# Optimization experiments

Hardware: AMD Instinct MI355X
Metric: run time of the kernel (lower is better)

The kernel has to match this reference:

```python
import math
import jax
import jax.numpy as jnp
from jax import lax
import numpy as np

D_MODEL = 1024
BATCH = 4
SEQ = 4096
DEPTH = 4

GRID_W = 64
CTX_LEN = 256
N_MIXERS = 4
N_MOD = 9
D_FF = 2816
EPS = 1e-6
ROPE_BASE = 10000.0
ROPE_DIM = 64
Q_BLOCK = 128
NEG_INF = -1e30

MLA_HEADS = 8
MLA_Q_RANK = 512
MLA_KV_RANK = 256
MLA_NOPE = 128
MLA_ROPE = ROPE_DIM
MLA_V = 128

SWA_Q_HEADS = 16
SWA_KV_HEADS = 4
SWA_GROUP = SWA_Q_HEADS // SWA_KV_HEADS
SWA_HEAD_DIM = ROPE_DIM
SWA_WINDOW = 128

NA_HEADS = 16
NA_HEAD_DIM = D_MODEL // NA_HEADS
NA_KH = 8
NA_KW = 16

DIFF_HEADS = 8
DIFF_HEAD_DIM = ROPE_DIM


def rms_norm(x, g):
    xf = x.astype(jnp.float32)
    y = xf * lax.rsqrt(jnp.mean(xf * xf, axis=-1, keepdims=True) + EPS)
    return (y * g.astype(jnp.float32)).astype(x.dtype)


def modulate(h, shift, scale):
    return h * (1.0 + scale) + shift


def swiglu(h, w_in, w_out):
    g, u = jnp.split(h @ w_in, 2, axis=-1)
    return (jax.nn.silu(g) * u) @ w_out


def axial_rope_tables(L, dim):
    t = jnp.arange(L, dtype=jnp.int32)
    row = (t // GRID_W).astype(jnp.float32)
    col = (t % GRID_W).astype(jnp.float32)
    n_freq = dim // 4
    inv = jnp.exp(-math.log(ROPE_BASE) * jnp.arange(n_freq, dtype=jnp.float32) / n_freq)
    ang = jnp.concatenate([row[:, None] * inv, col[:, None] * inv], axis=-1)
    return jnp.cos(ang), jnp.sin(ang)


def apply_rope(x, cos, sin):
    half = x.shape[-1] // 2
    x1 = x[..., :half].astype(jnp.float32)
    x2 = x[..., half:].astype(jnp.float32)
    return jnp.concatenate([x1 * cos - x2 * sin, x1 * sin + x2 * cos], axis=-1).astype(x.dtype)


def softmax32(s):
    return jax.nn.softmax(s.astype(jnp.float32), axis=-1)


def joint_softmax(*scores):
    sizes = [s.shape[-1] for s in scores]
    p = softmax32(jnp.concatenate([s.astype(jnp.float32) for s in scores], axis=-1))
    cuts = [int(v) for v in np.cumsum(sizes)[:-1]]
    return jnp.split(p, cuts, axis=-1)


def to_blocks(t):
    lead = t.shape[:-2]
    L, d = t.shape[-2], t.shape[-1]
    t = t.reshape(lead + (L // Q_BLOCK, Q_BLOCK, d))
    return jnp.moveaxis(t, -3, 0)


def from_blocks(t):
    t = jnp.moveaxis(t, 0, -3)
    lead = t.shape[:-3]
    nb, qb, d = t.shape[-3], t.shape[-2], t.shape[-1]
    return t.reshape(lead + (nb * qb, d))


def merge_heads(o):
    B, H, N, d = o.shape
    return o.transpose(0, 2, 1, 3).reshape(B, N, H * d)


def pv(eq, p, v):
    return jnp.einsum(eq, p.astype(v.dtype), v)


def mla_mixer(hx, hc, w_down, q_norm, kv_norm, w_uq, w_ukv, w_o, cos, sin, ctx_out):
    H = MLA_HEADS
    scale = (MLA_NOPE + MLA_ROPE) ** -0.5

    def project(h):
        B, N, _ = h.shape
        d = h @ w_down
        cq = rms_norm(d[..., :MLA_Q_RANK], q_norm)
        ckv = rms_norm(d[..., MLA_Q_RANK:MLA_Q_RANK + MLA_KV_RANK], kv_norm)
        k_rope = d[..., MLA_Q_RANK + MLA_KV_RANK:]
        q = (cq @ w_uq).reshape(B, N, H, MLA_NOPE + MLA_ROPE).transpose(0, 2, 1, 3)
        kv = (ckv @ w_ukv).reshape(B, N, H, MLA_NOPE + MLA_V).transpose(0, 2, 1, 3)
        return q[..., :MLA_NOPE], q[..., MLA_NOPE:], kv[..., :MLA_NOPE], k_rope, kv[..., MLA_NOPE:]

    qn_x, qr_x, kn_x, kr_x, v_x = project(hx)
    qn_c, qr_c, kn_c, kr_c, v_c = project(hc)
    qr_x_rot = apply_rope(qr_x, cos, sin)
    kr_x_rot = apply_rope(kr_x, cos, sin)

    def scores(qn, qr, kn, kr):
        s = jnp.einsum('bhqd,bhkd->bhqk', qn, kn) + jnp.einsum('bhqr,bkr->bhqk', qr, kr)
        return s.astype(jnp.float32) * scale

    def block(args):
        qn, qr_rot, qr_pl = args
        p_x, p_c = joint_softmax(scores(qn, qr_rot, kn_x, kr_x_rot), scores(qn, qr_pl, kn_c, kr_c))
        return pv('bhqk,bhkd->bhqd', p_x, v_x) + pv('bhqk,bhkd->bhqd', p_c, v_c)

    o_x = from_blocks(lax.map(block, (to_blocks(qn_x), to_blocks(qr_x_rot), to_blocks(qr_x))))
    out_x = merge_heads(o_x) @ w_o
    out_c = None
    if ctx_out:
        p = softmax32(scores(qn_c, qr_c, kn_c, kr_c))
        out_c = merge_heads(pv('bhqk,bhkd->bhqd', p, v_c)) @ w_o
    return out_x, out_c


def swa_mixer(hx, hc, w_qkv, sink, w_o, cos, sin, ctx_out):
    Hk, G, Dh = SWA_KV_HEADS, SWA_GROUP, SWA_HEAD_DIM
    scale = Dh ** -0.5

    def project(h):
        B, N, _ = h.shape
        p = h @ w_qkv
        q = p[..., :Hk * G * Dh].reshape(B, N, Hk, G, Dh).transpose(0, 2, 3, 1, 4)
        k = p[..., Hk * G * Dh:(Hk * G + Hk) * Dh].reshape(B, N, Hk, Dh).transpose(0, 2, 1, 3)
        v = p[..., (Hk * G + Hk) * Dh:].reshape(B, N, Hk, Dh).transpose(0, 2, 1, 3)
        return q, k, v

    B, L, _ = hx.shape
    C = hc.shape[1]
    q_x, k_x, v_x = project(hx)
    q_c, k_c, v_c = project(hc)
    q_x_rot = apply_rope(q_x, cos, sin)
    k_x_rot = apply_rope(k_x, cos, sin)
    pad = ((0, 0), (0, 0), (SWA_WINDOW, SWA_WINDOW), (0, 0))
    k_pad = jnp.pad(k_x_rot, pad)
    v_pad = jnp.pad(v_x, pad)
    span = Q_BLOCK + 2 * SWA_WINDOW
    qi = jnp.arange(Q_BLOCK)
    kj = jnp.arange(span)
    sink_b = sink.reshape(Hk, G)[None, :, :, None, None].astype(jnp.float32)

    def ctx_scores(q):
        return jnp.einsum('bkgqd,bkcd->bkgqc', q, k_c).astype(jnp.float32) * scale

    def block(args):
        n, q_rot, q_pl = args
        start = n * Q_BLOCK
        k_b = lax.dynamic_slice_in_dim(k_pad, start, span, axis=2)
        v_b = lax.dynamic_slice_in_dim(v_pad, start, span, axis=2)
        qpos = start + qi
        kpos = start - SWA_WINDOW + kj
        valid = ((jnp.abs(kpos[None, :] - qpos[:, None]) <= SWA_WINDOW)
                 & (kpos[None, :] >= 0) & (kpos[None, :] < L))
        s_w = jnp.einsum('bkgqd,bkjd->bkgqj', q_rot, k_b).astype(jnp.float32) * scale
        s_w = jnp.where(valid, s_w, NEG_INF)
        s_c = ctx_scores(q_pl)
        s_s = jnp.broadcast_to(sink_b, s_c.shape[:-1] + (1,))
        p_w, p_c, _ = joint_softmax(s_w, s_c, s_s)
        return pv('bkgqj,bkjd->bkgqd', p_w, v_b) + pv('bkgqc,bkcd->bkgqd', p_c, v_c)

    nb = L // Q_BLOCK
    o = from_blocks(lax.map(block, (jnp.arange(nb), to_blocks(q_x_rot), to_blocks(q_x))))
    out_x = o.transpose(0, 3, 1, 2, 4).reshape(B, L, Hk * G * Dh) @ w_o
    out_c = None
    if ctx_out:
        s_c = ctx_scores(q_c)
        s_s = jnp.broadcast_to(sink_b, s_c.shape[:-1] + (1,))
        p_c, _ = joint_softmax(s_c, s_s)
        o_c = pv('bkgqc,bkcd->bkgqd', p_c, v_c)
        out_c = o_c.transpose(0, 3, 1, 2, 4).reshape(B, C, Hk * G * Dh) @ w_o
    return out_x, out_c


def na_mixer(hx, hc, w_qkv, rpb, w_o, ctx_out):
    H, Dh = NA_HEADS, NA_HEAD_DIM
    scale = Dh ** -0.5

    def project(h):
        B, N, _ = h.shape
        p = (h @ w_qkv).reshape(B, N, 3, H, Dh).transpose(2, 0, 3, 1, 4)
        return p[0], p[1], p[2]

    B, L, _ = hx.shape
    rows = L // GRID_W
    kh = min(NA_KH, rows)
    kw = NA_KW
    q_x, k_x, v_x = project(hx)
    q_c, k_c, v_c = project(hc)
    col = jnp.arange(GRID_W)
    col_start = jnp.clip(col - kw // 2, 0, GRID_W - kw)
    key_cols = col_start[:, None] + jnp.arange(kw)[None, :]
    col_off = key_cols - col[:, None] + (NA_KW - 1)

    def block(args):
        r, q_row = args
        row_start = jnp.clip(r - kh // 2, 0, rows - kh)
        key_rows = row_start + jnp.arange(kh)
        idx = (key_rows[None, :, None] * GRID_W + key_cols[:, None, :]).reshape(-1)
        k_g = jnp.take(k_x, idx, axis=2).reshape(B, H, GRID_W, kh * kw, Dh)
        v_g = jnp.take(v_x, idx, axis=2).reshape(B, H, GRID_W, kh * kw, Dh)
        row_off = key_rows - r + (NA_KH - 1)
        bias = rpb[:, row_off[None, :, None], col_off[:, None, :]]
        bias = bias.reshape(H, GRID_W, kh * kw).astype(jnp.float32)
        s_n = jnp.einsum('bhqd,bhqkd->bhqk', q_row, k_g).astype(jnp.float32) * scale + bias[None]
        s_c = jnp.einsum('bhqd,bhcd->bhqc', q_row, k_c).astype(jnp.float32) * scale
        p_n, p_c = joint_softmax(s_n, s_c)
        return pv('bhqk,bhqkd->bhqd', p_n, v_g) + pv('bhqc,bhcd->bhqd', p_c, v_c)

    q_rows = q_x.reshape(B, H, rows, GRID_W, Dh).transpose(2, 0, 1, 3, 4)
    o = lax.map(block, (jnp.arange(rows), q_rows))
    out_x = o.transpose(1, 0, 3, 2, 4).reshape(B, L, H * Dh) @ w_o
    out_c = None
    if ctx_out:
        p = softmax32(jnp.einsum('bhqd,bhcd->bhqc', q_c, k_c).astype(jnp.float32) * scale)
        out_c = merge_heads(pv('bhqc,bhcd->bhqd', p, v_c)) @ w_o
    return out_x, out_c


def diff_mixer(hx, hc, w_qkv, lam_params, norm_g, w_o, cos, sin, lam_init, ctx_out):
    H, Dh = DIFF_HEADS, DIFF_HEAD_DIM
    scale = Dh ** -0.5

    def project(h):
        B, N, _ = h.shape
        p = h @ w_qkv
        q = p[..., :H * 2 * Dh].reshape(B, N, H, 2, Dh).transpose(0, 2, 3, 1, 4)
        k = p[..., H * 2 * Dh:H * 4 * Dh].reshape(B, N, H, 2, Dh).transpose(0, 2, 3, 1, 4)
        v = p[..., H * 4 * Dh:].reshape(B, N, H, 2 * Dh).transpose(0, 2, 1, 3)
        return q, k, v

    q_x, k_x, v_x = project(hx)
    q_c, k_c, v_c = project(hc)
    q_x_rot = apply_rope(q_x, cos, sin)
    k_x_rot = apply_rope(k_x, cos, sin)
    lp = lam_params.astype(jnp.float32)
    lam = jnp.exp(jnp.sum(lp[0] * lp[1])) - jnp.exp(jnp.sum(lp[2] * lp[3])) + lam_init

    def scores(q, k):
        return jnp.einsum('bhiqd,bhikd->bhiqk', q, k).astype(jnp.float32) * scale

    def block(args):
        q_rot, q_pl = args
        p_x, p_c = joint_softmax(scores(q_rot, k_x_rot), scores(q_pl, k_c))
        a_x = p_x[:, :, 0] - lam * p_x[:, :, 1]
        a_c = p_c[:, :, 0] - lam * p_c[:, :, 1]
        return pv('bhqk,bhkd->bhqd', a_x, v_x) + pv('bhqk,bhkd->bhqd', a_c, v_c)

    def finish(o):
        return merge_heads(rms_norm(o, norm_g) * (1.0 - lam_init)) @ w_o

    o_x = from_blocks(lax.map(block, (to_blocks(q_x_rot), to_blocks(q_x))))
    out_x = finish(o_x)
    out_c = None
# ... rest of the reference not shown
```

## Files before the change

### kernel.hip

```cpp
#include <hip/hip_runtime.h>
#include <hip/hip_cooperative_groups.h>
#include <cstdio>
#include <cstdint>
namespace cg = cooperative_groups;

#ifndef MK_SINGLE
#define MK_SINGLE 1
#endif
#define PROBE_DUP 0

typedef unsigned short bf16_t;
typedef short bf16x8 __attribute__((ext_vector_type(8)));
typedef short s16x4 __attribute__((ext_vector_type(4)));
typedef float f32x4 __attribute__((ext_vector_type(4)));
typedef float f32x2 __attribute__((ext_vector_type(2)));
typedef float f32x16 __attribute__((ext_vector_type(16)));
typedef unsigned u32x4 __attribute__((ext_vector_type(4)));
typedef unsigned u32x2 __attribute__((ext_vector_type(2)));
typedef __bf16 bf2_t __attribute__((ext_vector_type(2)));
#define DI __device__ __forceinline__

constexpr int MT = 17408;
constexpr int NLAT = 16384;
constexpr int DM = 1024;
constexpr int DFF = 2816;
constexpr int NTHREADS = 512;
constexpr int LDS_BYTES = 131072 + 16;
constexpr float EPSV = 1e-6f;
constexpr float LOG2E = 1.4426950408889634f;

constexpr size_t al256(size_t x) { return (x + 255) & ~(size_t)255; }
constexpr size_t OFF_BAR = 0;
constexpr size_t OFF_MODS = 16384;
constexpr size_t OFF_COS = al256(OFF_MODS + (size_t)4 * 5 * 9216 * 4);
constexpr size_t OFF_SIN = al256(OFF_COS + (size_t)4096 * 32 * 4);
constexpr size_t OFF_STATS = al256(OFF_SIN + (size_t)4096 * 32 * 4);
constexpr size_t OFF_X = al256(OFF_STATS + (size_t)MT * 16 * 4);
constexpr size_t OFF_H = al256(OFF_X + (size_t)MT * 1024 * 4);
constexpr size_t OFF_W = al256(OFF_H + (size_t)MT * 1024 * 2);
constexpr size_t W_IN = 0;
constexpr size_t W_OUT = W_IN + (size_t)8 * 5632 * 1024;
constexpr size_t W_MLA_DOWN = W_OUT + (size_t)8 * 1024 * 2816;
constexpr size_t W_MLA_UQ = W_MLA_DOWN + (size_t)1024 * 1024;
constexpr size_t W_MLA_UK = W_MLA_UQ + (size_t)1536 * 512;
constexpr size_t W_MLA_UV = W_MLA_UK + (size_t)1024 * 256;
constexpr size_t W_MLA_WO = W_MLA_UV + (size_t)1024 * 256;
constexpr size_t W_SWA_QK = W_MLA_WO + (size_t)1024 * 1024;
constexpr size_t W_SWA_V = W_SWA_QK + (size_t)1280 * 1024;
constexpr size_t W_SWA_WO = W_SWA_V + (size_t)256 * 1024;
constexpr size_t W_NA_QK = W_SWA_WO + (size_t)1024 * 1024;
constexpr size_t W_NA_V = W_NA_QK + (size_t)2048 * 1024;
constexpr size_t W_NA_WO = W_NA_V + (size_t)1024 * 1024;
constexpr size_t W_DIFF_QK = W_NA_WO + (size_t)1024 * 1024;
constexpr size_t W_DIFF_V = W_DIFF_QK + (size_t)2048 * 1024;
constexpr size_t W_DIFF_WO = W_DIFF_V + (size_t)1024 * 1024;
constexpr size_t W_TOTAL = W_DIFF_WO + (size_t)1024 * 1024;
constexpr size_t OFF_R = al256(OFF_W + W_TOTAL * 2);
constexpr size_t R_Q = 0;
constexpr size_t R_K = al256(R_Q + (size_t)MT * 2048 * 2);
constexpr size_t R_VT = al256(R_K + (size_t)MT * 1536 * 2);
constexpr size_t R_DRAW = al256(R_VT + (size_t)1024 * MT * 2);
constexpr size_t R_END = al256(R_DRAW + (size_t)MT * 1024 * 2);
// ... 81 lines not shown
            __builtin_amdgcn_fence(__ATOMIC_ACQUIRE, "agent");
            asm volatile("s_waitcnt vmcnt(0)" ::: "memory");
        }
    }
    __syncthreads();
}

constexpr int BM = 256, BK = 64, HALF = 128, HT = HALF * BK;
DI int lds_byte(int r, int c) {
    int st = (r >> 4) * 2 + (c >> 5), rr = r & 15, cc = c & 31, ob = rr * 64 + cc * 2;
    return st * 1024 + (ob ^ (((ob >> 9) & 1) << 5));
}
DI void stage_rc(int b, int& R, int& C) {
    int st = b / 1024, sb = b % 1024, swz = sb ^ (((sb >> 9) & 1) << 5);
    R = (st >> 1) * 16 + swz / 64; C = (st & 1) * 32 + (swz % 64) / 2;
}

enum { EPI_RESID = 0, EPI_RESID_ATOMIC, EPI_SWIGLU, EPI_PLAIN2, EPI_ROPE, EPI_MLA_DOWN, EPI_MLA_Q, EPI_MLA_K, EPI_VT };

struct GemmJob {
    const bf16_t* A; const bf16_t* B; int lda, ldb, M, N, K, epi;
    void* o0; void* o1; float* o2; const float* f0; const float* f1; int i0; float s0; int ksplit, row0;
};

DI void gemm_epilogue(const GemmJob& J, f32x4 (&acc)[2][2][4][2], int brow, int bcol, int wr, int wc, int fr, int fq, int ks) {
    const int epi = J.epi;
    if (epi == EPI_RESID) {
        const float* gp = J.f0 + (size_t)mod_row(brow) * 9216;
        const float cf = J.s0;
        f32x4 gv[2][2];
#pragma unroll
        for (int bj = 0; bj < 2; ++bj)
#pragma unroll
            for (int n = 0; n < 2; ++n) gv[bj][n] = *(const f32x4*)(gp + bcol + bj * HALF + wc * 32 + fq * 8 + n * 4) * cf;
#pragma unroll
        for (int ai = 0; ai < 2; ++ai) {
            f32x4 xv[4][2][2];
#pragma unroll
            for (int m = 0; m < 4; ++m) {
                const float* xp = (const float*)J.o0 + (size_t)(brow + ai * HALF + wr * 64 + m * 16 + fr) * DM + bcol + wc * 32 + fq * 8;
#pragma unroll
                for (int bj = 0; bj < 2; ++bj)
#pragma unroll
                    for (int n = 0; n < 2; ++n) xv[m][bj][n] = *(const f32x4*)(xp + bj * HALF + n * 4);
            }
            __builtin_amdgcn_sched_barrier(0);
#pragma unroll
            for (int m = 0; m < 4; ++m) {
                float* xp = (float*)J.o0 + (size_t)(brow + ai * HALF + wr * 64 + m * 16 + fr) * DM + bcol + wc * 32 + fq * 8;
#pragma unroll
                for (int bj = 0; bj < 2; ++bj)
#pragma unroll
                    for (int n = 0; n < 2; ++n) *(f32x4*)(xp + bj * HALF + n * 4) = xv[m][bj][n] + gv[bj][n] * acc[ai][bj][m][n];
            }
            __builtin_amdgcn_sched_barrier(0);
        }
        return;
    }
#pragma unroll
    for (int ai = 0; ai < 2; ++ai)
#pragma unroll
        for (int m = 0; m < 4; ++m) {
            const int row = brow + ai * HALF + wr * 64 + m * 16 + fr;
            if (epi == EPI_RESID) {
                const float* gp = J.f0 + (size_t)mod_row(row) * 9216;
                float* xp = (float*)J.o0 + (size_t)row * DM;
                const float cf = J.s0;
#pragma unroll
                for (int bj = 0; bj < 2; ++bj)
#pragma unroll
                    for (int n = 0; n < 2; ++n) {
                        const int col = bcol + bj * HALF + wc * 32 + n * 16 + fq * 4;
                        f32x4 g = *(const f32x4*)(gp + col);
                        f32x4 x = *(const f32x4*)(xp + col);
                        x += (g * cf) * acc[ai][bj][m][n];
                        *(f32x4*)(xp + col) = x;
                    }
            } else if (epi == EPI_RESID_ATOMIC) {
                const float* gp = J.f0 + (size_t)mod_row(row) * 9216;
                float* pp = J.o2 + ((size_t)ks * (MT - NLAT) + (row - NLAT)) * DM;
                const float cf = J.s0;
#pragma unroll
                for (int bj = 0; bj < 2; ++bj)
#pragma unroll
                    for (int n = 0; n < 2; ++n) {
                        const int col = bcol + bj * HALF + wc * 32 + fq * 8 + n * 4;
                        f32x4 g = *(const f32x4*)(gp + col);
                        *(f32x4*)(pp + col) = (g * cf) * acc[ai][bj][m][n];
                    }
            } else if (epi == EPI_SWIGLU) {
                bf16_t* op = (bf16_t*)J.o0 + (size_t)row * DFF + (bcol >> 1) + wc * 32 + fq * 8;
                f32x4 o0, o1;
#pragma unroll
                for (int j = 0; j < 4; ++j) { o0[j] = siluf(acc[ai][0][m][0][j]) * acc[ai][1][m][0][j]; o1[j] = siluf(acc[ai][0][m][1][j]) * acc[ai][1][m][1][j]; }
                u32x4 w; { const u32x2 a = pack4(o0), b = pack4(o1); w.x = a.x; w.y = a.y; w.z = b.x; w.w = b.y; }
                *(u32x4*)op = w;
            } else if (epi == EPI_PLAIN2) {
                bf16_t* q = (bf16_t*)J.o0 + (size_t)row * 1024;
                bf16_t* k = (bf16_t*)J.o1 + (size_t)row * 1024;
#pragma unroll
                for (int bj = 0; bj < 2; ++bj)
#pragma unroll
                    for (int n = 0; n < 2; ++n) {
                        const int col = bcol + bj * HALF + wc * 32 + n * 16 + fq * 4;
                        bf16_t* d = col < 1024 ? q + col : k + (col - 1024);
                        *(u32x2*)d = pack4(acc[ai][bj][m][n]);
                    }
            } else if (epi == EPI_ROPE) {
                const int NQH = J.i0, NKH = (J.N >> 6) - NQH;
                const bool latent = row < NLAT;
                const int pos = row & 4095;
#pragma unroll
                for (int bj = 0; bj < 2; ++bj) {
                    const int gcol = bcol + bj * HALF + wc * 32;
                    const int head64 = gcol >> 6, di = ((gcol >> 5) & 1) * 16 + fq * 4;
                    f32x4 v0 = acc[ai][bj][m][0], v1 = acc[ai][bj][m][1], r1 = v0, r2 = v1;
                    if (latent) {
                        f32x4 c4 = *(const f32x4*)(J.f0 + pos * 32 + di), s4 = *(const f32x4*)(J.f1 + pos * 32 + di);
                        r1 = v0 * c4 - v1 * s4; r2 = v0 * s4 + v1 * c4;
// ... 196 lines not shown
    const bf16_t* vt; bf16_t* ao;
    int NH; int ctx_units; float scale;
    const float* sink; const float* rpb; const float* lamp; const float* ng; float lam_init;
};

DI int crow(int i, int h) { return (i & 3) + 8 * (i >> 2) + 4 * h; }

template <int DQK, int DV, int MODE, bool PAIR>
DI void attn_phase(const AttnArgs& a, char* lds, const int tid) {
    constexpr int KW = PAIR ? 128 : DQK;
    constexpr int KST = KW * 2 + 16;
    constexpr int VST = 136;
    constexpr int KBYTES = 64 * KST, VBYTES = DV * VST, BUF = KBYTES + VBYTES;
    constexpr int QB = PAIR ? 128 : 256;
    constexpr int NQB = 4096 / QB;
    constexpr int NS = DQK / 16, NDB = DV / 32;
    constexpr int KCH = (64 * KW * 2 / 16) / NTHREADS;
    constexpr int VCH = (DV * 128 / 16) / NTHREADS;
    constexpr int NOPE = DQK - 64;
    static_assert(2 * BUF <= 120 * 1024, "lds");
    const int wave = tid >> 6, lane = tid & 63, r = lane & 31, h = lane >> 5;
    const int x32 = (lane ^ 32) << 2;
    const int wq = PAIR ? (wave & 3) : wave, gsel = PAIR ? (wave >> 2) : 0;
    const int koff = gsel * 64;
    const float cs = a.scale * LOG2E;
    float* rpbL = (float*)(lds + 122880);
    const int n_lat = 4 * a.NH * NQB;
    const int n_units = n_lat + (a.ctx_units ? 4 * a.NH : 0);
    float lam = 0.f;
    if (PAIR) {
        float p0 = a.lamp[lane] * a.lamp[64 + lane], p1 = a.lamp[128 + lane] * a.lamp[192 + lane];
        p0 = wave_sum(p0, lane); p1 = wave_sum(p1, lane);
        lam = __expf(p0) - __expf(p1) + a.lam_init;
        lam = __int_as_float(__builtin_amdgcn_readfirstlane(__float_as_int(lam)));
    }
    for (int u = blockIdx.x; u < n_units; u += gridDim.x) {
        const bool isctx = u >= n_lat;
        int b, hh, qb;
        if (!isctx) { qb = u % NQB; hh = (u / NQB) % a.NH; b = u / (NQB * a.NH); }
        else { const int v = u - n_lat; qb = 0; hh = v % a.NH; b = v / a.NH; }
        const int tokq0 = isctx ? (NLAT + b * 256) : (b * 4096 + qb * QB);
        const int tokq = tokq0 + wq * 32 + r;
        const int qhead = PAIR ? 2 * hh + gsel : hh;
        const int kvhead = (MODE == 1) ? (hh >> 2) : hh;
        const bf16_t* qp = a.q + (size_t)tokq * a.q_ts + qhead * a.q_hs;
        const bf16_t* kbase = a.k + kvhead * a.k_hs;
        const bf16_t* vbase = a.vt + (size_t)(kvhead * DV) * MT;
        int tlo = 0, thi = 0;
        if (!isctx) {
            if (MODE == 0) { tlo = 0; thi = 64; }
            else if (MODE == 1) { const int q0 = qb * QB; tlo = (q0 - 128) < 0 ? 0 : (q0 - 128) >> 6; thi = (q0 + QB + 128) >> 6; if (thi > 64) thi = 64; }
            else { const int r0 = qb * 4; int lo = r0 - 4; lo = lo < 0 ? 0 : (lo > 56 ? 56 : lo); int hi2 = r0 + 3 - 4; hi2 = hi2 < 0 ? 0 : (hi2 > 56 ? 56 : hi2); tlo = lo; thi = hi2 + 8; }
        }
        const int T = 4 + (thi - tlo);
        if (MODE == 2) {
            for (int i = tid; i < 465; i += NTHREADS) rpbL[i] = a.rpb[hh * 465 + i];
        }
        const int qpos = qb * QB + wq * 32 + r;
        const int qrow = qpos >> 6, qcol = qpos & 63;
        int cstart = qcol - 8; cstart = cstart < 0 ? 0 : (cstart > 48 ? 48 : cstart);
        int rstart = qrow - 4; rstart = rstart < 0 ? 0 : (rstart > 56 ? 56 : rstart);

        constexpr bool D2 = (KCH + VCH) <= 4;
        constexpr int NSET = D2 ? 2 : 1;
        u32x4 kreg[NSET][KCH], vreg[NSET][VCH];
        const __amdgpu_buffer_rsrc_t rs_k = __builtin_amdgcn_make_buffer_rsrc((void*)kbase, 0, 0x7fffffff, 0x00020000);
        const __amdgpu_buffer_rsrc_t rs_v = __builtin_amdgcn_make_buffer_rsrc((void*)vbase, 0, 0x7fffffff, 0x00020000);
// ... 2 lines not shown
            const int tok = tile_tok(t);
#pragma unroll
            for (int c = 0; c < KCH; ++c) { const int idx = tid + c * NTHREADS, row = idx / (KW / 8), ch = idx % (KW / 8);
                kreg[set][c] = __builtin_amdgcn_raw_buffer_load_b128(rs_k, (row * a.k_ts + ch * 8) * 2, tok * a.k_ts * 2, 0); }
#pragma unroll
            for (int c = 0; c < VCH; ++c) { const int idx = tid + c * NTHREADS, row = idx >> 3, ch = idx & 7;
                vreg[set][c] = __builtin_amdgcn_raw_buffer_load_b128(rs_v, (row * MT + ch * 8) * 2, tok * 2, 0); }
        };
        auto store_tile = [&](int buf, const int set) __attribute__((always_inline)) {
            char* kb = lds + buf * BUF; char* vb = kb + KBYTES;
#pragma unroll
            for (int c = 0; c < KCH; ++c) { const int idx = tid + c * NTHREADS, row = idx / (KW / 8), ch = idx % (KW / 8);
                *(u32x4*)(kb + row * KST + ch * 16) = kreg[set][c]; }
#pragma unroll
            for (int c = 0; c < VCH; ++c) { const int idx = tid + c * NTHREADS, row = idx >> 3, ch = idx & 7;
                u32x2 w0 = {vreg[set][c].x, vreg[set][c].y}, w1 = {vreg[set][c].z, vreg[set][c].w};
                *(u32x2*)(vb + row * VST + ch * 16) = w0; *(u32x2*)(vb + row * VST + ch * 16 + 8) = w1; }
        };
        bf16x8 qf[NS];
        auto load_q = [&](bool lat) {
#pragma unroll
            for (int s = 0; s < NS; ++s) {
                const int off = (s * 16 < NOPE) ? s * 16 : ((lat ? a.q_rot : a.q_plain) + s * 16 - NOPE);
                qf[s] = *(const bf16x8*)(qp + off + 8 * h);
            }
        };
        f32x16 ot[NDB];
#pragma unroll
        for (int d = 0; d < NDB; ++d)
#pragma unroll
            for (int i = 0; i < 16; ++i) ot[d][i] = 0.f;
        float m_run = -1e30f, l_run = 0.f;

        if constexpr (PAIR) {
            static_assert(!PAIR || 3 * BUF <= 120 * 1024, "lds ring");
            auto s_block = [&](const char* kt_l, const int kb, f32x16& stv) __attribute__((always_inline)) {
                bf16x8 kf[NS];
#pragma unroll
                for (int s = 0; s < NS; ++s) kf[s] = *(const bf16x8*)(kt_l + (32 * kb + r) * KST + (koff + 8 * h) * 2 + s * 32);
#pragma unroll
                for (int i = 0; i < 16; ++i) stv[i] = 0.f;
#pragma unroll
                for (int s = 0; s < NS; ++s) stv = __builtin_amdgcn_mfma_f32_32x32x16_bf16(kf[s], qf[s], stv, 0, 0, 0);
            };
            auto sm_pv = [&](f32x16& stv, const char* vt_l, const int kb) __attribute__((always_inline)) {
                s16x4 vlo[NDB], vhi[NDB];
#pragma unroll
                for (int d = 0; d < NDB; ++d) {
                    const char* vp = vt_l + (32 * d + r) * VST + (32 * kb + 4 * h) * 2;
                    vlo[d] = *(const s16x4*)vp; vhi[d] = *(const s16x4*)(vp + 16);
                }
                float mx = -3e38f;
#pragma unroll
                for (int i = 0; i < 16; ++i) mx = fmaxf(mx, stv[i]);
                mx *= cs;
                mx = fmaxf(mx, bperm(mx, x32));
                const float m_new = fmaxf(m_run, mx);
                if (__any(m_new > m_run)) {
                    const float alpha = fexp2(m_run - m_new);
                    l_run *= alpha;
#pragma unroll
                    for (int d = 0; d < NDB; ++d)
#pragma unroll
                        for (int i = 0; i < 16; ++i) ot[d][i] *= alpha;
                }
                m_run = m_new;
                float rs = 0.f;
#pragma unroll
                for (int i = 0; i < 16; ++i) { const float p = fexp2(__builtin_fmaf(stv[i], cs, -m_new)); stv[i] = p; rs += p; }
                l_run += rs;
#pragma unroll
                for (int s2 = 0; s2 < 2; ++s2) {
                    u32x4 pw;
                    pw.x = pack2(stv[8 * s2 + 0], stv[8 * s2 + 1]); pw.y = pack2(stv[8 * s2 + 2], stv[8 * s2 + 3]);
                    pw.z = pack2(stv[8 * s2 + 4], stv[8 * s2 + 5]); pw.w = pack2(stv[8 * s2 + 6], stv[8 * s2 + 7]);
                    const bf16x8 pf = __builtin_bit_cast(bf16x8, pw);
#pragma unroll
                    for (int d = 0; d < NDB; ++d) {
                        const bf16x8 vf = __builtin_shufflevector(vlo[d], vhi[d], 0, 1, 2, 3, 4, 5, 6, 7);
                        ot[d] = __builtin_amdgcn_mfma_f32_32x32x16_bf16(vf, pf, ot[d], 0, 0, 0);
                    }
                    if (s2 == 0) {
#pragma unroll
                        for (int d = 0; d < NDB; ++d) {
                            const char* vp = vt_l + (32 * d + r) * VST + (32 * kb + 16 + 4 * h) * 2;
                            vlo[d] = *(const s16x4*)vp; vhi[d] = *(const s16x4*)(vp + 16);
                        }
                    }
                }
            };
            load_tile(0, 0); store_tile(0, 0);
            load_tile(1, 1); store_tile(1, 1);
            load_q(false);
            __syncthreads();
            load_tile(2, 0);
            f32x16 st_cur, st_n;
            s_block(lds, 0, st_cur);
            auto pbody = [&](const int t, const int PAR, const bool RELOAD) __attribute__((always_inline)) {
                load_tile(t + 3 < T ? t + 3 : T - 1, PAR ^ 1);
                const char* kt_l = lds + (t % 3) * BUF;
                const char* vt_l = kt_l + KBYTES;
                s_block(kt_l, 1, st_n);
                sm_pv(st_cur, vt_l, 0);
#pragma unroll
                for (int i = 0; i < 16; ++i) st_cur[i] = st_n[i];
                if (RELOAD) load_q(true);
                s_block(lds + ((t + 1) % 3) * BUF, 0, st_n);
                sm_pv(st_cur, vt_l, 1);
#pragma unroll
                for (int i = 0; i < 16; ++i) st_cur[i] = st_n[i];
                store_tile((t + 2) % 3, PAR);
                __syncthreads();
            };
            pbody(0, 0, false); pbody(1, 1, false); pbody(2, 0, false); pbody(3, 1, true);
            for (int t = 4; t < T; t += 2) { pbody(t, 0, false); pbody(t + 1, 1, false); }
        } else {
        load_tile(0, 0); store_tile(0, 0);
        if (D2) load_tile(T > 1 ? 1 : 0, 1);
        load_q(false);
        __syncthreads();
        auto tile_body = [&](const int t, const bool LAT, const int PAR) __attribute__((always_inline)) {
            if (D2) load_tile(t + 2 < T ? t + 2 : T - 1, PAR);
            else load_tile(t + 1 < T ? t + 1 : T - 1, 0);
            const char* kb_l = lds + (t & 1) * BUF; const char* vb_l = kb_l + KBYTES;
            bool skip = false;
            const int kt = tlo + t - 4;
            if (LAT) {
                if (MODE == 1) { const int ts = kt * 64, qw = qb * QB + wq * 32; skip = (ts + 63 < qw - 128) || (ts > qw + 31 + 128); }
                if (MODE == 2) { skip = (kt < rstart) || (kt >= rstart + 8); }
            }
            if (!skip) {
              if constexpr (DQK == 64) {
                constexpr int G = (NS <= 4) ? NS : 6;
                constexpr bool VBOTH = (DV == 64);
                f32x16 st[2];
#pragma unroll
                for (int i = 0; i < 16; ++i) { st[0][i] = 0.f; st[1][i] = 0.f; }
#pragma unroll
                for (int g0 = 0; g0 < NS; g0 += G) {
                    bf16x8 ka[G], kc[G];
#pragma unroll
                    for (int s = 0; s < G; ++s) {
                        ka[s] = *(const bf16x8*)(kb_l + r * KST + (koff + 8 * h) * 2 + (g0 + s) * 32);
                        kc[s] = *(const bf16x8*)(kb_l + (32 + r) * KST + (koff + 8 * h) * 2 + (g0 + s) * 32);
                    }
                    __builtin_amdgcn_sched_barrier(0);
#pragma unroll
                    for (int s = 0; s < G; ++s) {
                        st[0] = __builtin_amdgcn_mfma_f32_32x32x16_bf16(ka[s], qf[g0 + s], st[0], 0, 0, 0);
// ... 8 lines not shown
#pragma unroll
                        for (int d = 0; d < NDB; ++d) {
                            const char* vp = vb_l + (32 * d + r) * VST + (32 * kb + 16 * s2 + 4 * h) * 2;
                            vlo[kb][s2][d] = *(const s16x4*)vp; vhi[kb][s2][d] = *(const s16x4*)(vp + 16);
                        }
                __builtin_amdgcn_sched_barrier(0);
                const bool MASKED = (MODE != 0) && LAT;
                float mx = -3e38f;
                if (MASKED) {
#pragma unroll
                    for (int kb = 0; kb < 2; ++kb)
#pragma unroll
                        for (int i = 0; i < 16; ++i) {
                            float tv = st[kb][i] * cs;
                            if (MODE == 1) {
                                const int d = kt * 64 + 32 * kb + crow(i, h) - qpos; const bool valid = (d <= 128) && (d >= -128); tv = valid ? tv : -1e30f;
                            } else if (MODE == 2) {
                                const int kc2 = 32 * kb + crow(i, h);
                                const bool valid = (kc2 >= cstart) && (kc2 < cstart + 16);
                                int bi = (kt - qrow + 7) * 31 + (kc2 - qcol + 15); bi = valid ? bi : 0;
                                const float bias = rpbL[bi];
                                tv = valid ? (tv + bias * LOG2E) : -1e30f;
                            }
                            st[kb][i] = tv; mx = fmaxf(mx, tv);
                        }
                } else {
#pragma unroll
                    for (int kb = 0; kb < 2; ++kb)
#pragma unroll
                        for (int i = 0; i < 16; ++i) mx = fmaxf(mx, st[kb][i]);
                    mx *= cs;
                }
                mx = fmaxf(mx, bperm(mx, x32));
                const float m_new = fmaxf(m_run, mx);
                if (__any(m_new > m_run)) {
                    const float alpha = fexp2(m_run - m_new);
                    l_run *= alpha;
#pragma unroll
                    for (int d = 0; d < NDB; ++d)
#pragma unroll
                        for (int i = 0; i < 16; ++i) ot[d][i] *= alpha;
                }
                m_run = m_new;
                float rs = 0.f;
#pragma unroll
                for (int kb = 0; kb < 2; ++kb)
#pragma unroll
                    for (int i = 0; i < 16; ++i) {
                        const float p = MASKED ? fexp2(st[kb][i] - m_new) : fexp2(__builtin_fmaf(st[kb][i], cs, -m_new));
                        st[kb][i] = p; rs += p;
                    }
                l_run += rs;
#pragma unroll
                for (int kb = 0; kb < 2; ++kb) {
                    if (!VBOTH && kb == 1) {
#pragma unroll
                        for (int s2 = 0; s2 < 2; ++s2)
#pragma unroll
                            for (int d = 0; d < NDB; ++d) {
                                const char* vp = vb_l + (32 * d + r) * VST + (32 + 16 * s2 + 4 * h) * 2;
                                vlo[0][s2][d] = *(const s16x4*)vp; vhi[0][s2][d] = *(const s16x4*)(vp + 16);
                            }
                    }
                    const int vs = VBOTH ? kb : 0;
#pragma unroll
                    for (int s2 = 0; s2 < 2; ++s2) {
                        u32x4 pw;
                        pw.x = pack2(st[kb][8 * s2 + 0], st[kb][8 * s2 + 1]); pw.y = pack2(st[kb][8 * s2 + 2], st[kb][8 * s2 + 3]);
                        pw.z = pack2(st[kb][8 * s2 + 4], st[kb][8 * s2 + 5]); pw.w = pack2(st[kb][8 * s2 + 6], st[kb][8 * s2 + 7]);
                        const bf16x8 pf = __builtin_bit_cast(bf16x8, pw);
#pragma unroll
                        for (int d = 0; d < NDB; ++d) {
                            const bf16x8 vf = __builtin_shufflevector(vlo[vs][s2][d], vhi[vs][s2][d], 0, 1, 2, 3, 4, 5, 6, 7);
                            ot[d] = __builtin_amdgcn_mfma_f32_32x32x16_bf16(vf, pf, ot[d], 0, 0, 0);
                        }
                    }
// ... 19 lines not shown
                            const char* vp = vb_l + (32 * d + r) * VST + (32 * kb + 16 * s2 + 4 * h) * 2;
                            vlo[s2][d] = *(const s16x4*)vp; vhi[s2][d] = *(const s16x4*)(vp + 16);
                        }
                    if (kb == 0) {
                        if (PREK) {
#pragma unroll
                            for (int s = 0; s < NS; ++s) kf[s] = *(const bf16x8*)(kb_l + (32 + r) * KST + (koff + 8 * h) * 2 + s * 32);
                        }
                    }
                    __builtin_amdgcn_sched_barrier(0);
                    const bool MASKED = (MODE != 0) && LAT;
                    float mx = -3e38f;
                    if (MASKED) {
#pragma unroll
                        for (int i = 0; i < 16; ++i) {
                            float tv = st[i] * cs;
                            if (MODE == 1) {
                                const int d = kt * 64 + 32 * kb + crow(i, h) - qpos; const bool valid = (d <= 128) && (d >= -128); tv = valid ? tv : -1e30f;
                            } else if (MODE == 2) {
                                const int kc = 32 * kb + crow(i, h);
                                const bool valid = (kc >= cstart) && (kc < cstart + 16);
                                int bi = (kt - qrow + 7) * 31 + (kc - qcol + 15); bi = valid ? bi : 0;
                                const float bias = rpbL[bi];
                                tv = valid ? (tv + bias * LOG2E) : -1e30f;
                            }
                            st[i] = tv; mx = fmaxf(mx, tv);
                        }
                    } else {
#pragma unroll
                        for (int i = 0; i < 16; ++i) mx = fmaxf(mx, st[i]);
                        mx *= cs;
                    }
                    mx = fmaxf(mx, bperm(mx, x32));
                    const float m_new = fmaxf(m_run, mx);
                    if (__any(m_new > m_run)) {
                        const float alpha = fexp2(m_run - m_new);
                        l_run *= alpha;
#pragma unroll
                        for (int d = 0; d < NDB; ++d)
#pragma unroll
                            for (int i = 0; i < 16; ++i) ot[d][i] *= alpha;
                    }
                    m_run = m_new;
                    float rs = 0.f;
                    if (MASKED) {
#pragma unroll
                        for (int i = 0; i < 16; ++i) { const float p = fexp2(st[i] - m_new); st[i] = p; rs += p; }
                    } else {
#pragma unroll
                        for (int i = 0; i < 16; ++i) { const float p = fexp2(__builtin_fmaf(st[i], cs, -m_new)); st[i] = p; rs += p; }
                    }
                    l_run += rs;
#pragma unroll
                    for (int s2 = 0; s2 < 2; ++s2) {
                        u32x4 pw;
                        pw.x = pack2(st[8 * s2 + 0], st[8 * s2 + 1]); pw.y = pack2(st[8 * s2 + 2], st[8 * s2 + 3]);
                        pw.z = pack2(st[8 * s2 + 4], st[8 * s2 + 5]); pw.w = pack2(st[8 * s2 + 6], st[8 * s2 + 7]);
                        const bf16x8 pf = __builtin_bit_cast(bf16x8, pw);
#pragma unroll
                        for (int d = 0; d < NDB; ++d) {
                            const bf16x8 vf = __builtin_shufflevector(vlo[s2][d], vhi[s2][d], 0, 1, 2, 3, 4, 5, 6, 7);
                            ot[d] = __builtin_amdgcn_mfma_f32_32x32x16_bf16(vf, pf, ot[d], 0, 0, 0);
                        }
                    }
                    if (kb == 0) {
                        if (!PREK) {
#pragma unroll
                            for (int s = 0; s < NS; ++s) kf[s] = *(const bf16x8*)(kb_l + (32 + r) * KST + (koff + 8 * h) * 2 + s * 32);
                        }
                    }
                }
              }
            }
            store_tile((t + 1) & 1, D2 ? (PAR ^ 1) : 0);
            __syncthreads();
        };
        for (int t = 0; t < 4; t += 2) { tile_body(t, false, 0); tile_body(t + 1, false, 1); }
        if (T > 4) {
            load_q(true);
            for (int t = 4; t < T; t += 2) { tile_body(t, true, 0); if (t + 1 < T) tile_body(t + 1, true, 1); }
        }
        }
        float l_tot = l_run + bperm(l_run, x32);
        if (MODE == 1) l_tot += fexp2(a.sink[hh] * LOG2E - m_run);
        const float inv = 1.0f / l_tot;
        if (!PAIR) {
            bf16_t* op = a.ao + (size_t)tokq * 1024 + hh * DV;
#pragma unroll
            for (int d = 0; d < NDB; ++d)
#pragma unroll
                for (int g = 0; g < 4; ++g) {
                    f32x4 v = {ot[d][4 * g] * inv, ot[d][4 * g + 1] * inv, ot[d][4 * g + 2] * inv, ot[d][4 * g + 3] * inv};
                    *(u32x2*)(op + 32 * d + 8 * g + 4 * h) = pack4(v);
                }
        } else {
            float* ex = (float*)lds;
            if (gsel == 1) {
#pragma unroll
                for (int d = 0; d < NDB; ++d)
#pragma unroll
                    for (int i = 0; i < 16; ++i) ex[(wq * 128 + 32 * d + crow(i, h)) * 32 + r] = ot[d][i] * inv;
            }
            __syncthreads();
            if (gsel == 0) {
                float ss = 0.f;
#pragma unroll
                for (int d = 0; d < NDB; ++d)
#pragma unroll
                    for (int i = 0; i < 16; ++i) {
                        const float o1 = ex[(wq * 128 + 32 * d + crow(i, h)) * 32 + r];
                        const float v = ot[d][i] * inv - lam * o1;
                        ot[d][i] = v; ss += v * v;
                    }
                ss += bperm(ss, x32);
                const float rstd = rsqrtf(ss * (1.0f / 128.0f) + EPSV) * (1.0f - a.lam_init);
// ... 46 lines not shown
    }
}

DI void final_phase(const float* X, const float* g, float* out, const int tid) {
    const int wave = tid >> 6, lane = tid & 63;
    const int gw = blockIdx.x * 8 + wave, nw = gridDim.x * 8;
    for (int row = gw; row < NLAT; row += nw) {
        const float* xp = X + (size_t)row * DM;
        f32x4 v[4]; float ss = 0.f;
#pragma unroll
        for (int i = 0; i < 4; ++i) { v[i] = *(const f32x4*)(xp + i * 256 + lane * 4); ss += v[i][0] * v[i][0] + v[i][1] * v[i][1] + v[i][2] * v[i][2] + v[i][3] * v[i][3]; }
        ss = wave_sum(ss, lane);
        const float rstd = rsqrtf(ss * (1.0f / 1024.0f) + EPSV);
#pragma unroll
        for (int i = 0; i < 4; ++i) {
            const int col = i * 256 + lane * 4;
            f32x4 gg = *(const f32x4*)(g + col);
            *(f32x4*)(out + (size_t)row * DM + col) = (v[i] * rstd) * gg;
        }
    }
}

struct ConvJob { const float* src; int srcN, K, dstN, mode, coloff; const float* scale; size_t dst; };

DI int rope_dim(int w, int grp) { return (w < 16) ? grp * 16 + w : 32 + grp * 16 + (w - 16); }
DI int conv_perm(int mode, int coloff, int n) {
    switch (mode) {
    case 0: return coloff + n;
    case 1: { const int t = n >> 8, q = n & 255, bj = q >> 7, wcc = (q & 127) >> 5, nn = (q & 31) >> 4, i = q & 15;
              return (bj ? 2816 : 0) + t * 128 + wcc * 32 + (i >> 2) * 8 + nn * 4 + (i & 3); }
    case 2: { const int blk = n >> 6, grp = (n >> 5) & 1, w = n & 31; return coloff + blk * 64 + rope_dim(w, grp); }
    case 3: { if (n < 768) return n; if (n >= 832) return -1; const int rr = n - 768; return 768 + rope_dim(rr & 31, rr >> 5); }
    case 4: { const int g = n >> 5, head = g / 6, gi = g - head * 6, w = n & 31; if (gi < 4) return head * 192 + gi * 32 + w; return head * 192 + 128 + rope_dim(w, gi - 4); }
    case 7: { const int i = n & 15, nn = (n >> 4) & 1; return (n & ~31) + 8 * (i >> 2) + 4 * nn + (i & 3); }
    case 5: return (n >> 7) * 256 + (n & 127);
    default: return (n >> 7) * 256 + 128 + (n & 127);
    }
}

DI ConvJob get_conv_job(const Params& p, int j) {
    ConvJob c; c.scale = nullptr; c.coloff = 0; c.mode = 0; c.K = 1024; c.srcN = 1024; c.dstN = 1024;
    if (j < 8) { c.src = p.in[8] + (size_t)j * 1024 * 5632; c.srcN = 5632; c.dstN = 5632; c.mode = 1; c.dst = W_IN + (size_t)j * 5632 * 1024; }
    else if (j < 16) { c.src = p.in[9] + (size_t)(j - 8) * 2816 * 1024; c.K = 2816; c.mode = 7; c.dst = W_OUT + (size_t)(j - 8) * 1024 * 2816; }
    else switch (j) {
    case 16: c.src = p.in[10]; c.srcN = 832; c.mode = 3; c.dst = W_MLA_DOWN; break;
    case 17: c.src = p.in[13]; c.srcN = 1536; c.K = 512; c.dstN = 1536; c.mode = 4; c.scale = p.in[11]; c.dst = W_MLA_UQ; break;
    case 18: c.src = p.in[14]; c.srcN = 2048; c.K = 256; c.mode = 5; c.scale = p.in[12]; c.dst = W_MLA_UK; break;
    case 19: c.src = p.in[14]; c.srcN = 2048; c.K = 256; c.mode = 6; c.scale = p.in[12]; c.dst = W_MLA_UV; break;
    case 20: c.src = p.in[15]; c.mode = 7; c.dst = W_MLA_WO; break;
    case 21: c.src = p.in[16]; c.srcN = 1536; c.dstN = 1280; c.mode = 2; c.dst = W_SWA_QK; break;
    case 22: c.src = p.in[16]; c.srcN = 1536; c.dstN = 256; c.coloff = 1280; c.dst = W_SWA_V; break;
    case 23: c.src = p.in[18]; c.mode = 7; c.dst = W_SWA_WO; break;
    case 24: c.src = p.in[19]; c.srcN = 3072; c.dstN = 2048; c.dst = W_NA_QK; break;
    case 25: c.src = p.in[19]; c.srcN = 3072; c.coloff = 2048; c.dst = W_NA_V; break;
    case 26: c.src = p.in[21]; c.mode = 7; c.dst = W_NA_WO; break;
    case 27: c.src = p.in[22]; c.srcN = 3072; c.dstN = 2048; c.mode = 2; c.dst = W_DIFF_QK; break;
    case 28: c.src = p.in[22]; c.srcN = 3072; c.coloff = 2048; c.dst = W_DIFF_V; break;
    default: c.src = p.in[25]; c.mode = 7; c.dst = W_DIFF_WO; break;
    }
    return c;
}
constexpr int N_CONV = 30;

DI void prep_phase(const Params& p, char* lds, const int tid) {
    bf16_t* W = (bf16_t*)(p.ws + OFF_W);
    {
        constexpr int TST = 528;
        int rot = 0;
        for (int j = 0; j < N_CONV; ++j) {
            const ConvJob c = get_conv_job(p, j);
            const int nkt = c.K / 256, units = (c.dstN / 64) * nkt;
            int first = (int)blockIdx.x - rot; if (first < 0) first += gridDim.x;
            for (int u = first; u < units; u += gridDim.x) {
                const int ntile = u / nkt, kt = u % nkt;
                const int nl = tid & 63, kk = tid >> 6;
                const int sc = conv_perm(c.mode, c.coloff, ntile * 64 + nl);
                const int k0 = kt * 256 + kk * 32;
                float v[32];
#pragma unroll
                for (int i = 0; i < 32; ++i) v[i] = (sc >= 0) ? c.src[(size_t)(k0 + i) * c.srcN + sc] : 0.f;
                if (c.scale) {
#pragma unroll
                    for (int i = 0; i < 32; ++i) v[i] *= c.scale[k0 + i];
                }
#pragma unroll
                for (int i = 0; i < 16; ++i) *(unsigned*)(lds + nl * TST + (kk * 32 + 2 * i) * 2) = pack2(v[2 * i], v[2 * i + 1]);
                __syncthreads();
#pragma unroll
                for (int i = 0; i < 4; ++i) {
                    const int idx = tid + i * NTHREADS, n = idx >> 5, ch = idx & 31;
                    u32x4 w = *(const u32x4*)(lds + n * TST + ch * 16);
// ... 252 lines not shown
```

Measured before the change: 5.265 ms.

## Use lazy softmax rescaling and drop paired-head pipelined attention path

Online softmax now rescales its running accumulators only when a new block max exceeds the running max by more than a fixed threshold, avoiding frequent rescale passes over the output registers. The dedicated three-stage pipelined path for paired (differential) attention is removed, so that mode falls back to the generic loop. The residual epilogue's column permutation (mode 7 weight layout) is reverted to the plain layout, and the readfirstlane on lambda is dropped. Lazy rescaling risks larger exponent values in fp32/bf16, and removing the paired path may lose overlap.

```diff
diff --git a/kernel.hip b/kernel.hip
--- a/kernel.hip
+++ b/kernel.hip
@@ -28,6 +28,7 @@
 constexpr int LDS_BYTES = 131072 + 16;
 constexpr float EPSV = 1e-6f;
 constexpr float LOG2E = 1.4426950408889634f;
+constexpr float RESCALE_THR = 8.0f;
 
 constexpr size_t al256(size_t x) { return (x + 255) & ~(size_t)255; }
 constexpr size_t OFF_BAR = 0;
@@ -175,26 +176,26 @@
 #pragma unroll
         for (int bj = 0; bj < 2; ++bj)
 #pragma unroll
-            for (int n = 0; n < 2; ++n) gv[bj][n] = *(const f32x4*)(gp + bcol + bj * HALF + wc * 32 + fq * 8 + n * 4) * cf;
+            for (int n = 0; n < 2; ++n) gv[bj][n] = *(const f32x4*)(gp + bcol + bj * HALF + wc * 32 + n * 16 + fq * 4) * cf;
 #pragma unroll
         for (int ai = 0; ai < 2; ++ai) {
             f32x4 xv[4][2][2];
 #pragma unroll
             for (int m = 0; m < 4; ++m) {
-                const float* xp = (const float*)J.o0 + (size_t)(brow + ai * HALF + wr * 64 + m * 16 + fr) * DM + bcol + wc * 32 + fq * 8;
+                const float* xp = (const float*)J.o0 + (size_t)(brow + ai * HALF + wr * 64 + m * 16 + fr) * DM + bcol + wc * 32 + fq * 4;
 #pragma unroll
                 for (int bj = 0; bj < 2; ++bj)
 #pragma unroll
-                    for (int n = 0; n < 2; ++n) xv[m][bj][n] = *(const f32x4*)(xp + bj * HALF + n * 4);
+                    for (int n = 0; n < 2; ++n) xv[m][bj][n] = *(const f32x4*)(xp + bj * HALF + n * 16);
             }
             __builtin_amdgcn_sched_barrier(0);
 #pragma unroll
             for (int m = 0; m < 4; ++m) {
-                float* xp = (float*)J.o0 + (size_t)(brow + ai * HALF + wr * 64 + m * 16 + fr) * DM + bcol + wc * 32 + fq * 8;
+                float* xp = (float*)J.o0 + (size_t)(brow + ai * HALF + wr * 64 + m * 16 + fr) * DM + bcol + wc * 32 + fq * 4;
 #pragma unroll
                 for (int bj = 0; bj < 2; ++bj)
 #pragma unroll
-                    for (int n = 0; n < 2; ++n) *(f32x4*)(xp + bj * HALF + n * 4) = xv[m][bj][n] + gv[bj][n] * acc[ai][bj][m][n];
+                    for (int n = 0; n < 2; ++n) *(f32x4*)(xp + bj * HALF + n * 16) = xv[m][bj][n] + gv[bj][n] * acc[ai][bj][m][n];
             }
             __builtin_amdgcn_sched_barrier(0);
         }
@@ -227,7 +228,7 @@
                 for (int bj = 0; bj < 2; ++bj)
 #pragma unroll
                     for (int n = 0; n < 2; ++n) {
-                        const int col = bcol + bj * HALF + wc * 32 + fq * 8 + n * 4;
+                        const int col = bcol + bj * HALF + wc * 32 + n * 16 + fq * 4;
                         f32x4 g = *(const f32x4*)(gp + col);
                         *(f32x4*)(pp + col) = (g * cf) * acc[ai][bj][m][n];
                     }
@@ -490,7 +491,6 @@
         float p0 = a.lamp[lane] * a.lamp[64 + lane], p1 = a.lamp[128 + lane] * a.lamp[192 + lane];
         p0 = wave_sum(p0, lane); p1 = wave_sum(p1, lane);
         lam = __expf(p0) - __expf(p1) + a.lam_init;
-        lam = __int_as_float(__builtin_amdgcn_readfirstlane(__float_as_int(lam)));
     }
     for (int u = blockIdx.x; u < n_units; u += gridDim.x) {
         const bool isctx = u >= n_lat;
@@ -559,89 +559,6 @@
             for (int i = 0; i < 16; ++i) ot[d][i] = 0.f;
         float m_run = -1e30f, l_run = 0.f;
 
-        if constexpr (PAIR) {
-            static_assert(!PAIR || 3 * BUF <= 120 * 1024, "lds ring");
-            auto s_block = [&](const char* kt_l, const int kb, f32x16& stv) __attribute__((always_inline)) {
-                bf16x8 kf[NS];
-#pragma unroll
-                for (int s = 0; s < NS; ++s) kf[s] = *(const bf16x8*)(kt_l + (32 * kb + r) * KST + (koff + 8 * h) * 2 + s * 32);
-#pragma unroll
-                for (int i = 0; i < 16; ++i) stv[i] = 0.f;
-#pragma unroll
-                for (int s = 0; s < NS; ++s) stv = __builtin_amdgcn_mfma_f32_32x32x16_bf16(kf[s], qf[s], stv, 0, 0, 0);
-            };
-            auto sm_pv = [&](f32x16& stv, const char* vt_l, const int kb) __attribute__((always_inline)) {
-                s16x4 vlo[NDB], vhi[NDB];
-#pragma unroll
-                for (int d = 0; d < NDB; ++d) {
-                    const char* vp = vt_l + (32 * d + r) * VST + (32 * kb + 4 * h) * 2;
-                    vlo[d] = *(const s16x4*)vp; vhi[d] = *(const s16x4*)(vp + 16);
-                }
-                float mx = -3e38f;
-#pragma unroll
-                for (int i = 0; i < 16; ++i) mx = fmaxf(mx, stv[i]);
-                mx *= cs;
-                mx = fmaxf(mx, bperm(mx, x32));
-                const float m_new = fmaxf(m_run, mx);
-                if (__any(m_new > m_run)) {
-                    const float alpha = fexp2(m_run - m_new);
-                    l_run *= alpha;
-#pragma unroll
-                    for (int d = 0; d < NDB; ++d)
-#pragma unroll
-                        for (int i = 0; i < 16; ++i) ot[d][i] *= alpha;
-                }
-                m_run = m_new;
-                float rs = 0.f;
-#pragma unroll
-                for (int i = 0; i < 16; ++i) { const float p = fexp2(__builtin_fmaf(stv[i], cs, -m_new)); stv[i] = p; rs += p; }
-                l_run += rs;
-#pragma unroll
-                for (int s2 = 0; s2 < 2; ++s2) {
-                    u32x4 pw;
-                    pw.x = pack2(stv[8 * s2 + 0], stv[8 * s2 + 1]); pw.y = pack2(stv[8 * s2 + 2], stv[8 * s2 + 3]);
-                    pw.z = pack2(stv[8 * s2 + 4], stv[8 * s2 + 5]); pw.w = pack2(stv[8 * s2 + 6], stv[8 * s2 + 7]);
-                    const bf16x8 pf = __builtin_bit_cast(bf16x8, pw);
-#pragma unroll
-                    for (int d = 0; d < NDB; ++d) {
-                        const bf16x8 vf = __builtin_shufflevector(vlo[d], vhi[d], 0, 1, 2, 3, 4, 5, 6, 7);
-                        ot[d] = __builtin_amdgcn_mfma_f32_32x32x16_bf16(vf, pf, ot[d], 0, 0, 0);
-                    }
-                    if (s2 == 0) {
-#pragma unroll
-                        for (int d = 0; d < NDB; ++d) {
-                            const char* vp = vt_l + (32 * d + r) * VST + (32 * kb + 16 + 4 * h) * 2;
-                            vlo[d] = *(const s16x4*)vp; vhi[d] = *(const s16x4*)(vp + 16);
-                        }
-                    }
-                }
-            };
-            load_tile(0, 0); store_tile(0, 0);
-            load_tile(1, 1); store_tile(1, 1);
-            load_q(false);
-            __syncthreads();
-            load_tile(2, 0);
-            f32x16 st_cur, st_n;
-            s_block(lds, 0, st_cur);
-            auto pbody = [&](const int t, const int PAR, const bool RELOAD) __attribute__((always_inline)) {
-                load_tile(t + 3 < T ? t + 3 : T - 1, PAR ^ 1);
-                const char* kt_l = lds + (t % 3) * BUF;
-                const char* vt_l = kt_l + KBYTES;
-                s_block(kt_l, 1, st_n);
-                sm_pv(st_cur, vt_l, 0);
-#pragma unroll
-                for (int i = 0; i < 16; ++i) st_cur[i] = st_n[i];
-                if (RELOAD) load_q(true);
-                s_block(lds + ((t + 1) % 3) * BUF, 0, st_n);
-                sm_pv(st_cur, vt_l, 1);
-#pragma unroll
-                for (int i = 0; i < 16; ++i) st_cur[i] = st_n[i];
-                store_tile((t + 2) % 3, PAR);
-                __syncthreads();
-            };
-            pbody(0, 0, false); pbody(1, 1, false); pbody(2, 0, false); pbody(3, 1, true);
-            for (int t = 4; t < T; t += 2) { pbody(t, 0, false); pbody(t + 1, 1, false); }
-        } else {
         load_tile(0, 0); store_tile(0, 0);
         if (D2) load_tile(T > 1 ? 1 : 0, 1);
         load_q(false);
@@ -716,16 +633,17 @@
                     mx *= cs;
                 }
                 mx = fmaxf(mx, bperm(mx, x32));
-                const float m_new = fmaxf(m_run, mx);
-                if (__any(m_new > m_run)) {
-                    const float alpha = fexp2(m_run - m_new);
+                if (__any(mx - m_run > RESCALE_THR)) {
+                    const float m_up = fmaxf(m_run, mx);
+                    const float alpha = fexp2(m_run - m_up);
                     l_run *= alpha;
 #pragma unroll
                     for (int d = 0; d < NDB; ++d)
 #pragma unroll
                         for (int i = 0; i < 16; ++i) ot[d][i] *= alpha;
+                    m_run = m_up;
                 }
-                m_run = m_new;
+                const float m_new = m_run;
                 float rs = 0.f;
 #pragma unroll
                 for (int kb = 0; kb < 2; ++kb)
@@ -811,16 +729,17 @@
                         mx *= cs;
                     }
                     mx = fmaxf(mx, bperm(mx, x32));
-                    const float m_new = fmaxf(m_run, mx);
-                    if (__any(m_new > m_run)) {
-                        const float alpha = fexp2(m_run - m_new);
+                    if (__any(mx - m_run > RESCALE_THR)) {
+                        const float m_up = fmaxf(m_run, mx);
+                        const float alpha = fexp2(m_run - m_up);
                         l_run *= alpha;
 #pragma unroll
                         for (int d = 0; d < NDB; ++d)
 #pragma unroll
                             for (int i = 0; i < 16; ++i) ot[d][i] *= alpha;
-                    }
-                    m_run = m_new;
+                        m_run = m_up;
+                    }
+                    const float m_new = m_run;
                     float rs = 0.f;
                     if (MASKED) {
 #pragma unroll
@@ -859,7 +778,6 @@
             load_q(true);
             for (int t = 4; t < T; t += 2) { tile_body(t, true, 0); if (t + 1 < T) tile_body(t + 1, true, 1); }
         }
-        }
         float l_tot = l_run + bperm(l_run, x32);
         if (MODE == 1) l_tot += fexp2(a.sink[hh] * LOG2E - m_run);
         const float inv = 1.0f / l_tot;
@@ -972,7 +890,6 @@
     case 2: { const int blk = n >> 6, grp = (n >> 5) & 1, w = n & 31; return coloff + blk * 64 + rope_dim(w, grp); }
     case 3: { if (n < 768) return n; if (n >= 832) return -1; const int rr = n - 768; return 768 + rope_dim(rr & 31, rr >> 5); }
     case 4: { const int g = n >> 5, head = g / 6, gi = g - head * 6, w = n & 31; if (gi < 4) return head * 192 + gi * 32 + w; return head * 192 + 128 + rope_dim(w, gi - 4); }
-    case 7: { const int i = n & 15, nn = (n >> 4) & 1; return (n & ~31) + 8 * (i >> 2) + 4 * nn + (i & 3); }
     case 5: return (n >> 7) * 256 + (n & 127);
     default: return (n >> 7) * 256 + 128 + (n & 127);
     }
@@ -981,22 +898,22 @@
 DI ConvJob get_conv_job(const Params& p, int j) {
     ConvJob c; c.scale = nullptr; c.coloff = 0; c.mode = 0; c.K = 1024; c.srcN = 1024; c.dstN = 1024;
     if (j < 8) { c.src = p.in[8] + (size_t)j * 1024 * 5632; c.srcN = 5632; c.dstN = 5632; c.mode = 1; c.dst = W_IN + (size_t)j * 5632 * 1024; }
-    else if (j < 16) { c.src = p.in[9] + (size_t)(j - 8) * 2816 * 1024; c.K = 2816; c.mode = 7; c.dst = W_OUT + (size_t)(j - 8) * 1024 * 2816; }
+    else if (j < 16) { c.src = p.in[9] + (size_t)(j - 8) * 2816 * 1024; c.K = 2816; c.dst = W_OUT + (size_t)(j - 8) * 1024 * 2816; }
     else switch (j) {
     case 16: c.src = p.in[10]; c.srcN = 832; c.mode = 3; c.dst = W_MLA_DOWN; break;
     case 17: c.src = p.in[13]; c.srcN = 1536; c.K = 512; c.dstN = 1536; c.mode = 4; c.scale = p.in[11]; c.dst = W_MLA_UQ; break;
     case 18: c.src = p.in[14]; c.srcN = 2048; c.K = 256; c.mode = 5; c.scale = p.in[12]; c.dst = W_MLA_UK; break;
     case 19: c.src = p.in[14]; c.srcN = 2048; c.K = 256; c.mode = 6; c.scale = p.in[12]; c.dst = W_MLA_UV; break;
-    case 20: c.src = p.in[15]; c.mode = 7; c.dst = W_MLA_WO; break;
+    case 20: c.src = p.in[15]; c.dst = W_MLA_WO; break;
     case 21: c.src = p.in[16]; c.srcN = 1536; c.dstN = 1280; c.mode = 2; c.dst = W_SWA_QK; break;
     case 22: c.src = p.in[16]; c.srcN = 1536; c.dstN = 256; c.coloff = 1280; c.dst = W_SWA_V; break;
-    case 23: c.src = p.in[18]; c.mode = 7; c.dst = W_SWA_WO; break;
+    case 23: c.src = p.in[18]; c.dst = W_SWA_WO; break;
     case 24: c.src = p.in[19]; c.srcN = 3072; c.dstN = 2048; c.dst = W_NA_QK; break;
     case 25: c.src = p.in[19]; c.srcN = 3072; c.coloff = 2048; c.dst = W_NA_V; break;
-    case 26: c.src = p.in[21]; c.mode = 7; c.dst = W_NA_WO; break;
+    case 26: c.src = p.in[21]; c.dst = W_NA_WO; break;
     case 27: c.src = p.in[22]; c.srcN = 3072; c.dstN = 2048; c.mode = 2; c.dst = W_DIFF_QK; break;
     case 28: c.src = p.in[22]; c.srcN = 3072; c.coloff = 2048; c.dst = W_DIFF_V; break;
-    default: c.src = p.in[25]; c.mode = 7; c.dst = W_DIFF_WO; break;
+    default: c.src = p.in[25]; c.dst = W_DIFF_WO; break;
     }
     return c;
 }
```

Result: faster. 5.116 ms (median of 2 runs) (-2.8%).
